# Kernel tuning notes

Hardware: AMD Instinct MI355X
Metric: run time of the kernel (lower is better)

Reference implementation:

```python
import math
import jax
import jax.numpy as jnp
from jax import lax

D_MODEL = 2048
BATCH = 2
SEQ = 4096
DEPTH = 4

GRID_W = 64
CTX_LEN = 256
N_MOD = 9
FFN_RES = 0.5
D_FF = 5632
RMS_EPS = 1e-6
LN_EPS = 1e-5

D_MIX = D_MODEL
GROUP_W = D_MIX // 4

N_HEADS = 8
N_KV_HEADS = 2
HEAD_DIM = GROUP_W // N_HEADS
WINDOW = 128
BLOCK = 128
ROPE_BASE = 10000.0
NEG_INF = -1e30

SSM_H = 16
SSM_G = GROUP_W // SSM_H
SSM_P = 64
DT_MIN = 1e-3
DT_MAX = 1e-1
LAMBDA_RE_MAX = -1e-4

CONV_K = 31

FFT_HEADS = 4

KV_W = N_KV_HEADS * HEAD_DIM
K_OFF = 0
V_OFF = K_OFF + KV_W
SSM_OFF = V_OFF + KV_W
Q_OFF = SSM_OFF + GROUP_W
CONV_OFF = Q_OFF + GROUP_W
FFT_OFF = CONV_OFF + 2 * GROUP_W
D_IN = FFT_OFF + GROUP_W
CTX_COLS = Q_OFF


def _rms_norm(x, g):
    xf = x.astype(jnp.float32)
    y = xf * lax.rsqrt(jnp.mean(xf * xf, axis=-1, keepdims=True) + RMS_EPS)
    return (y * g.astype(jnp.float32)).astype(x.dtype)


def _layer_norm(x, g, b):
    xf = x.astype(jnp.float32)
    mu = jnp.mean(xf, axis=-1, keepdims=True)
    var = jnp.mean(jnp.square(xf - mu), axis=-1, keepdims=True)
    y = (xf - mu) * lax.rsqrt(var + LN_EPS)
    return (y * g.astype(jnp.float32) + b.astype(jnp.float32)).astype(x.dtype)


def _swiglu(h, wi, wo):
    gt, up = jnp.split(h @ wi, 2, axis=-1)
    return (jax.nn.silu(gt) * up) @ wo


def _ffn_sublayer(s, mod, k, g_pre, g_post, wi, wo):
    shift, scale, gate = mod[3 * k], mod[3 * k + 1], mod[3 * k + 2]
    h = _rms_norm(s, g_pre) * (1 + scale) + shift
    return s + FFN_RES * gate * _rms_norm(_swiglu(h, wi, wo), g_post)


def _rope_1d(x, pos):
    half = x.shape[-1] // 2
    inv = ROPE_BASE ** (-jnp.arange(half, dtype=jnp.float32) / half)
    ang = pos.astype(jnp.float32)[:, None] * inv[None, :]
    cos = jnp.cos(ang)[:, None, :]
    sin = jnp.sin(ang)[:, None, :]
    xf = x.astype(jnp.float32)
    x1, x2 = xf[..., :half], xf[..., half:]
    return jnp.concatenate([x1 * cos - x2 * sin, x2 * cos + x1 * sin], axis=-1).astype(x.dtype)


def _axial_rope(x, row, col):
    r = x.shape[-1] // 2
    return jnp.concatenate([_rope_1d(x[..., :r], row), _rope_1d(x[..., r:], col)], axis=-1)


def _window_attention(q, k, v, kc, vc, sink):
    bsz, L = q.shape[0], q.shape[1]
    C = kc.shape[1]
    nb = L // BLOCK
    grp = N_HEADS // N_KV_HEADS
    scale = HEAD_DIM ** -0.5
    qb = q.reshape(bsz, nb, BLOCK, N_KV_HEADS, grp, HEAD_DIM)

    def band(t):
        tp = jnp.pad(t, ((0, 0), (BLOCK, BLOCK), (0, 0), (0, 0)))
        tp = tp.reshape(bsz, nb + 2, BLOCK, N_KV_HEADS, HEAD_DIM)
        return jnp.concatenate([tp[:, :-2], tp[:, 1:-1], tp[:, 2:]], axis=2)

    kb, vb = band(k), band(v)
    s_loc = jnp.einsum('bnqkgd,bnskd->bnkgqs', qb, kb, preferred_element_type=jnp.float32) * scale
    qpos = jnp.arange(nb)[:, None, None] * BLOCK + jnp.arange(BLOCK)[None, :, None]
    kpos = jnp.arange(nb)[:, None, None] * BLOCK - BLOCK + jnp.arange(3 * BLOCK)[None, None, :]
    valid = (jnp.abs(qpos - kpos) <= WINDOW) & (kpos >= 0) & (kpos < L)
    s_loc = jnp.where(valid[None, :, None, None], s_loc, NEG_INF)
    s_ctx = jnp.einsum('bnqkgd,bckd->bnkgqc', qb, kc, preferred_element_type=jnp.float32) * scale
    s_sink = jnp.broadcast_to(
        sink.astype(jnp.float32).reshape(N_KV_HEADS, grp)[None, None, :, :, None, None],
        s_loc.shape[:-1] + (1,))
    p = jax.nn.softmax(jnp.concatenate([s_loc, s_ctx, s_sink], axis=-1), axis=-1)
    n_loc = 3 * BLOCK
    p_loc = p[..., :n_loc].astype(vb.dtype)
    p_ctx = p[..., n_loc:n_loc + C].astype(vc.dtype)
    o = (jnp.einsum('bnkgqs,bnskd->bnqkgd', p_loc, vb)
         + jnp.einsum('bnkgqc,bckd->bnqkgd', p_ctx, vc))
    return o.reshape(bsz, L, N_HEADS * HEAD_DIM)


def _ctx_attention(qc, kc, vc, sink):
    bsz, C = qc.shape[0], qc.shape[1]
    grp = N_HEADS // N_KV_HEADS
    qg = qc.reshape(bsz, C, N_KV_HEADS, grp, HEAD_DIM)
    s = jnp.einsum('bqkgd,bskd->bkgqs', qg, kc, preferred_element_type=jnp.float32) * HEAD_DIM ** -0.5
    s_sink = jnp.broadcast_to(
        sink.astype(jnp.float32).reshape(N_KV_HEADS, grp)[None, :, :, None, None], s.shape[:-1] + (1,))
    p = jax.nn.softmax(jnp.concatenate([s, s_sink], axis=-1), axis=-1)[..., :C].astype(vc.dtype)
    o = jnp.einsum('bkgqs,bskd->bqkgd', p, vc)
    return o.reshape(bsz, C, N_HEADS * HEAD_DIM)


def _ssm_discretize(lam_re, lam_im, log_dt, b_re, b_im):
    lr = jnp.minimum(lam_re.astype(jnp.float32), LAMBDA_RE_MAX)
    li = lam_im.astype(jnp.float32)
    dt = jnp.exp(log_dt.astype(jnp.float32))[:, None]
    mag = jnp.exp(lr * dt)
    a_re = mag * jnp.cos(li * dt)
    a_im = mag * jnp.sin(li * dt)
    den = lr * lr + li * li
    nr = a_re - 1.0
    coef_re = ((nr * lr + a_im * li) / den)[..., None]
    coef_im = ((a_im * lr - nr * li) / den)[..., None]
    br = b_re.astype(jnp.float32)
    bi = b_im.astype(jnp.float32)
    return a_re, a_im, coef_re * br - coef_im * bi, coef_re * bi + coef_im * br


def _scan_combine(e1, e2):
    a1r, a1i, b1r, b1i = e1
    a2r, a2i, b2r, b2i = e2
    return (a2r * a1r - a2i * a1i, a2r * a1i + a2i * a1r,
            a2r * b1r - a2i * b1i + b2r, a2r * b1i + a2i * b1r + b2i)


def _complex_scan(a_re, a_im, bu_re, bu_im, h0_re, h0_im, reverse):
    if h0_re is not None:
        first = -1 if reverse else 0
        bu_re = bu_re.at[:, first].add(a_re * h0_re - a_im * h0_im)
        bu_im = bu_im.at[:, first].add(a_re * h0_im + a_im * h0_re)
    ar = jnp.broadcast_to(a_re, bu_re.shape)
    ai = jnp.broadcast_to(a_im, bu_im.shape)
    _, _, h_re, h_im = lax.associative_scan(_scan_combine, (ar, ai, bu_re, bu_im), reverse=reverse, axis=1)
    return h_re, h_im


def _ssm_drive(u, bb_re, bb_im):
    return jnp.einsum('blgh,gph->blgp', u, bb_re), jnp.einsum('blgh,gph->blgp', u, bb_im)


def _ssm_readout(h_re, h_im, c_re, c_im):
    return jnp.einsum('blgp,ghp->blgh', h_re, c_re) - jnp.einsum('blgp,ghp->blgh', h_im, c_im)


def _ssm_glu(y, w, b):
    y = jax.nn.gelu(y)
    return y * jax.nn.sigmoid(y @ w.astype(jnp.float32) + b.astype(jnp.float32))


def _ssm_branch(u, uc, need_ctx, lam_re, lam_im, log_dt, b_re, b_im, c_re, c_im, d_skip, glu_w, glu_b):
    bsz, L = u.shape[0], u.shape[1]
    C = uc.shape[1]
    ul = u.astype(jnp.float32).reshape(bsz, L, SSM_G, SSM_H)
    ucg = uc.astype(jnp.float32).reshape(bsz, C, SSM_G, SSM_H)
    dsk = d_skip.astype(jnp.float32).reshape(SSM_G, SSM_H)
    y_l = dsk * ul
    y_c = dsk * ucg if need_ctx else None
    for dr, reverse in enumerate((False, True)):
        a_re, a_im, bb_re, bb_im = _ssm_discretize(lam_re[dr], lam_im[dr], log_dt[dr], b_re[dr], b_im[dr])
        cr = c_re[dr].astype(jnp.float32)
        ci = c_im[dr].astype(jnp.float32)
        bc_re, bc_im = _ssm_drive(ucg, bb_re, bb_im)
        hc_re, hc_im = _complex_scan(a_re, a_im, bc_re, bc_im, None, None, reverse)
        fin = 0 if reverse else -1
        bl_re, bl_im = _ssm_drive(ul, bb_re, bb_im)
        hl_re, hl_im = _complex_scan(a_re, a_im, bl_re, bl_im, hc_re[:, fin], hc_im[:, fin], reverse)
        y_l = y_l + _ssm_readout(hl_re, hl_im, cr, ci)
        if need_ctx:
            y_c = y_c + _ssm_readout(hc_re, hc_im, cr, ci)
    out_l = _ssm_glu(y_l.reshape(bsz, L, GROUP_W), glu_w, glu_b).astype(u.dtype)
    out_c = _ssm_glu(y_c.reshape(bsz, C, GROUP_W), glu_w, glu_b).astype(uc.dtype) if need_ctx else None
    return out_l, out_c


def _conv_branch(p, conv_w, conv_b, ln_g, ln_b):
    val, gt = jnp.split(p, 2, axis=-1)
    h = val * jax.nn.sigmoid(gt)
    h = lax.conv_general_dilated(
        h, conv_w.astype(h.dtype)[:, None, :], window_strides=(1,),
        padding=[(CONV_K // 2, CONV_K // 2)], dimension_numbers=('NWC', 'WIO', 'NWC'),
        feature_group_count=GROUP_W) + conv_b
    return jax.nn.silu(_layer_norm(h, ln_g, ln_b))


def _fourier_branch(p):
    bsz, L = p.shape[0], p.shape[1]
    f = p.astype(jnp.float32).reshape(bsz, L, FFT_HEADS, GROUP_W // FFT_HEADS)
    f = jnp.fft.fft2(f, axes=(1, 3), norm='ortho').real
    return f.reshape(bsz, L, GROUP_W).astype(p.dtype)


def _mixer(h, hc, row, col, need_ctx, w_in, w_out, sink, lam_re, lam_im, log_dt, b_re, b_im,
           c_re, c_im, d_skip, glu_w, glu_b, conv_w, conv_b, ln_g, ln_b):
    bsz, L = h.shape[0], h.shape[1]
    C = hc.shape[1]
    p = h @ w_in
    pc = hc @ (w_in if need_ctx else w_in[:, :CTX_COLS])
    q = _axial_rope(p[..., Q_OFF:CONV_OFF].reshape(bsz, L, N_HEADS, HEAD_DIM), row, col)
    k = _axial_rope(p[..., K_OFF:V_OFF].reshape(bsz, L, N_KV_HEADS, HEAD_DIM), row, col)
    v = p[..., V_OFF:SSM_OFF].reshape(bsz, L, N_KV_HEADS, HEAD_DIM)
    kc = pc[..., K_OFF:V_OFF].reshape(bsz, C, N_KV_HEADS, HEAD_DIM)
    vc = pc[..., V_OFF:SSM_OFF].reshape(bsz, C, N_KV_HEADS, HEAD_DIM)
    att = _window_attention(q, k, v, kc, vc, sink)
    ssm_l, ssm_c = _ssm_branch(p[..., SSM_OFF:Q_OFF], pc[..., SSM_OFF:Q_OFF], need_ctx, lam_re, lam_im,
                               log_dt, b_re, b_im, c_re, c_im, d_skip, glu_w, glu_b)
    conv_l = _conv_branch(p[..., CONV_OFF:FFT_OFF], conv_w, conv_b, ln_g, ln_b)
    fft_l = _fourier_branch(p[..., FFT_OFF:D_IN])
    out = jnp.concatenate([att, ssm_l, conv_l, fft_l], axis=-1) @ w_out
    if not need_ctx:
        return out, None
    qc = pc[..., Q_OFF:CONV_OFF].reshape(bsz, C, N_HEADS, HEAD_DIM)
    att_c = _ctx_attention(qc, kc, vc, sink)
    conv_c = _conv_branch(pc[..., CONV_OFF:FFT_OFF], conv_w, conv_b, ln_g, ln_b)
    fft_c = _fourier_branch(pc[..., FFT_OFF:D_IN])
    out_c = jnp.concatenate([att_c, ssm_c, conv_c, fft_c], axis=-1) @ w_out
    return out, out_c


def setup_inputs(seed: int = 0) -> dict:
# ... rest of the reference not shown
```

## Files before the change

### kernel.hip

```cpp
#include <hip/hip_runtime.h>
#include <cstdio>
#include <cstdint>
namespace pg8 {
#define PG8_LAS __attribute__((address_space(3)))
typedef unsigned short bf16_t;
typedef short bf16x8 __attribute__((ext_vector_type(8)));
typedef float f32x4 __attribute__((ext_vector_type(4)));
typedef unsigned u32x4 __attribute__((ext_vector_type(4)));
constexpr int BM = 256, BK = 64, HALF = 128, HTB = HALF * BK * 2  , STAGE_BYTES = 8 * HTB, NXCD = 8, WGM = 8;

__host__ __device__ __forceinline__ int lds_byte(int r, int c) { const int st = (r >> 4) * 2 + (c >> 5), rr = r & 15, cc = c & 31, ob = rr * 64 + cc * 2; return st * 1024 + (ob ^ (((ob >> 9) & 1) << 5)); }
__host__ __device__ __forceinline__ void stage_rc(int b, int& R, int& C) { const int st = b / 1024, sb = b % 1024, swz = sb ^ (((sb >> 9) & 1) << 5); R = (st >> 1) * 16 + swz / 64; C = (st & 1) * 32 + (swz % 64) / 2; }
__host__ __device__ __forceinline__ int perm32(int rho) { const int n = rho >> 4, i = rho & 15; return 8 * (i >> 2) + 4 * n + (i & 3); }

struct Unit { int pm, pn, k0, nt, ks; };
struct Gemm { const bf16_t* A; const bf16_t* Bt; int M, N, K; };

struct StaticOrder {
    int nM, nN, nwg, G, c, ntf;
    __host__ __device__ void init(int M, int N, int K, int G_, int c_) { nM = M / BM; nN = N / BM; nwg = nM * nN; G = G_; c = c_; ntf = K / BK; }
    __host__ __device__ __forceinline__ bool next(int i, Unit& u) const {
        const long L = (long)i * G + c; if (L >= nwg) return false;
        int wgid = (int)L; { const int q = nwg / NXCD, r = nwg % NXCD, xcd = wgid % NXCD, off = wgid / NXCD; wgid = (xcd < r ? xcd * (q + 1) : r * (q + 1) + (xcd - r) * q) + off; }
        const int nig = WGM * nN, gid = wgid / nig, fm = gid * WGM, gsz = (nM - fm) < WGM ? (nM - fm) : WGM;
// ... 303 lines not shown
constexpr size_t MiB = 1u << 20;
constexpr size_t WS_CTL = 0, CTL_ZERO_BYTES = 1 * MiB;
constexpr size_t WS_MOD = 1 * MiB;
constexpr size_t WS_ROPE = 2 * MiB;
constexpr size_t WS_TW = WS_ROPE + 65536;
constexpr size_t WS_SSMA = WS_ROPE + 131072;
constexpr size_t WS_SSMBB = 3 * MiB;
constexpr size_t WS_SSMCT = 5 * MiB;
constexpr size_t WS_WFOLD = 7 * MiB;
constexpr size_t WS_MODP = 23 * MiB;
constexpr size_t WS_WI = 50 * MiB;
constexpr size_t WS_WO = WS_WI + 352 * MiB;
constexpr size_t WS_WIN = WS_WO + 176 * MiB;
constexpr size_t WS_WOUT = WS_WIN + 44 * MiB;
constexpr size_t WS_X = WS_WOUT + 32 * MiB;
constexpr size_t WS_H = WS_X + 68 * MiB;
constexpr size_t WS_ACT = WS_H + 34 * MiB;
constexpr size_t WS_Y = WS_ACT + 94 * MiB;
constexpr size_t WS_P = WS_Y + 68 * MiB;
constexpr size_t WS_CAT = WS_P + 47 * MiB;
constexpr size_t WS_SSMWS = WS_CAT + 34 * MiB;
constexpr size_t WS_SSMWY = WS_SSMWS + 16 * MiB;
constexpr size_t WS_SSMS = WS_SSMWY + 32 * MiB;
constexpr size_t WS_HIN = WS_SSMS + 17 * MiB;
constexpr size_t WS_YG = WS_HIN + 9 * MiB;
constexpr size_t WS_GLUW = WS_YG + 9 * MiB;
constexpr size_t WS_A16 = WS_GLUW + 2 * MiB;
constexpr size_t WS_YP = WS_A16 + 1 * MiB;
constexpr size_t WS_COMB = WS_YP + 44 * MiB;
constexpr size_t WS_END = WS_COMB + 1 * MiB;
constexpr int NCR = R / 16;
constexpr int CW_CONVQ = 10240, CW_DONE = 12288;
constexpr int CW_QUEUE = 8192;
constexpr int CW_BAR = 4096;

constexpr int RING_BYTES = 131072;
constexpr int MISC_OFF = 147456 - 256;
constexpr int LDS_BYTES = 147456;

#define GAS __attribute__((address_space(1)))
#define LAS __attribute__((address_space(3)))
typedef unsigned short bf16;
typedef unsigned v4u __attribute__((ext_vector_type(4)));
typedef unsigned v2u __attribute__((ext_vector_type(2)));
typedef float f32x4 __attribute__((ext_vector_type(4)));
typedef float f32x2 __attribute__((ext_vector_type(2)));
#define LDS_WAIT() asm volatile("s_waitcnt lgkmcnt(0)" ::: "memory")
#define VM_WAIT() asm volatile("s_waitcnt vmcnt(0)" ::: "memory")
typedef float f32x2cv __attribute__((ext_vector_type(2))); typedef __bf16 bf16x2cv __attribute__((ext_vector_type(2)));
__device__ __forceinline__ unsigned pk2(float lo, float hi) { const f32x2cv v = {lo, hi}; return __builtin_bit_cast(unsigned, __builtin_convertvector(v, bf16x2cv)); }
// ... 132 lines not shown
        t.src = AR.in[I_GLUW] + (size_t)L * 512 * 512 + (size_t)(kb * 64) * 512 + nb * 64; t.dst = (bf16*)(ws + WS_GLUW) + (size_t)L * 512 * 512 + (size_t)(nb * 64) * 512 + kb * 64; t.ldw = 512; t.K = 512; return; }
    r -= CV_GLU;
    { const int kb = r / 8, nb = r % 8;
        t.src = (const float*)(ws + WS_WFOLD) + (size_t)L * DM * 512 + (size_t)(kb * 64) * 512 + nb * 64; t.dst = (bf16*)(ws + WS_WIN) + (size_t)L * DIN * DM + (size_t)(FFT_OFF + nb * 64) * DM + kb * 64; t.ldw = 512; t.K = DM; }
}
__device__ __forceinline__ void bg_static(Frame& F, const Args& AR, int L, int first, int n, int stride) {
    __syncthreads();
    LAS float* scr = (LAS float*)(F.lds + F.wave * TR_WAVE_BYTES);
    int it = first, left = n;
    if (left <= 0 || it >= CV_ITEMS) return;
    TrItem cur; conv_decode(AR, F.ws, L, it * 8 + F.wave, cur); f32x4 va[16]; tr_load(cur, va, F.lane);
#pragma unroll 1
    for (;;) {
        const int nx = it + stride; const bool more = left > 1 && nx < CV_ITEMS;
        TrItem nxt = cur; f32x4 vb[16];
        if (more) { conv_decode(AR, F.ws, L, nx * 8 + F.wave, nxt); tr_load(nxt, vb, F.lane); }
        tr_store(cur, va, scr, F.lane);
        if (!more) break;
#pragma unroll
        for (int i = 0; i < 16; ++i) va[i] = vb[i];
        cur = nxt; it = nx; --left;
    }
}
constexpr int BG_UP = 8, BG_IN = 7, BG_DN = 1, BG_OUT = 1, BG_CA = 3;
constexpr int BGB_UP1 = 0, BGB_UP2 = BGB_UP1 + 40 * BG_UP, BGB_IN = BGB_UP2 + 40 * BG_UP, BGB_DN1 = BGB_IN + 138 * BG_IN, BGB_DN2 = BGB_DN1 + 80 * BG_DN, BGB_OUT = BGB_DN2 + 80 * BG_DN,
              BGB_CA = BGB_OUT + 192 * BG_OUT, BGB_REST = BGB_CA + 128 * BG_CA;
static_assert(BGB_REST <= CV_ITEMS, "background item map");
__device__ __forceinline__ void bg_site(Frame& F, const Args& AR, int L, int base, int c0, int n) {
    if (F.G == 256 && F.bid >= c0) bg_static(F, AR, L, base + (F.bid - c0) * n, n, 1);
}
__device__ __forceinline__ void bg_drain(Frame& F, const Args& AR, int L) {
    const int base = F.G == 256 ? BGB_REST : 0;
    bg_static(F, AR, L, base + F.bid, (CV_ITEMS - base - F.bid + F.G - 1) / F.G, F.G);
}

__device__ __forceinline__ void p0a(Frame& F, const Args& AR) {
    unsigned char* ws = F.ws;
    const int gw = F.bid * NWAVES + F.wave, NGW = F.G * NWAVES;
    const int gt = F.bid * NTHR + F.tid, NGT = F.G * NTHR;
    {
        float* rope = (float*)(ws + WS_ROPE);
        for (int i = gt; i < 64 * 16; i += NGT) { const int pos = i >> 4, j = i & 15;
            const double inv = exp(-(double)j * (9.210340371976184 / 16.0)); const double t = (double)pos * inv * 0.15915494309189535; const double fr = t - rint(t);
            rope[2 * i] = (float)cospi(2.0 * fr); rope[2 * i + 1] = (float)sinpi(2.0 * fr); }
        float* tw = (float*)(ws + WS_TW);
        for (int i = gt; i < 4096; i += NGT) { const double fr = (double)i / 4096.0; tw[2 * i] = (float)cospi(2.0 * fr); tw[2 * i + 1] = (float)(-sinpi(2.0 * fr)); }
        float* sa = (float*)(ws + WS_SSMA); float* sbb = (float*)(ws + WS_SSMBB);
        for (int i = gt; i < DEPTH * 2 * 32 * 64; i += NGT) {
            const int ldg = i >> 6;
            const double lr = fmin((double)AR.in[I_LAMRE][i], -1e-4), li = (double)AR.in[I_LAMIM][i], dt = exp((double)AR.in[I_LOGDT][ldg]);
            const double mag = exp(lr * dt); const double t = li * dt * 0.15915494309189535; const double fr = t - rint(t);
            const double are = mag * cospi(2.0 * fr), aim = mag * sinpi(2.0 * fr);
            const double den = lr * lr + li * li, nr = are - 1.0;
            const double cre = (nr * lr + aim * li) / den, cim = (aim * lr - nr * li) / den;
            sa[2 * i] = (float)are; sa[2 * i + 1] = (float)aim;
            { const double mag16 = exp(lr * dt * 16.0); const double t16 = li * dt * 16.0 * 0.15915494309189535; const double f16 = t16 - rint(t16);
              float* a16 = (float*)(ws + WS_A16); a16[2 * i] = (float)(mag16 * cospi(2.0 * f16)); a16[2 * i + 1] = (float)(mag16 * sinpi(2.0 * f16)); }
            for (int h = 0; h < 16; ++h) { const double br = (double)AR.in[I_BRE][(size_t)i * 16 + h], bi = (double)AR.in[I_BIM][(size_t)i * 16 + h];
                sbb[((size_t)i * 16 + h) * 2] = (float)(cre * br - cim * bi); sbb[((size_t)i * 16 + h) * 2 + 1] = (float)(cre * bi + cim * br); }
        }
        float* sct = (float*)(ws + WS_SSMCT);
        for (int i = gt; i < DEPTH * 2 * 64 * 512; i += NGT) { const int ch = i & 511, p = (i >> 9) & 63, ld = i >> 15;
            const size_t src = ((size_t)ld * 512 + ch) * 64 + p; sct[2 * (size_t)i] = AR.in[I_CRE][src]; sct[2 * (size_t)i + 1] = AR.in[I_CIM][src]; }
    }
    {
        LAS float* sv = (LAS float*)F.lds;
        for (int i = F.tid; i < 3 * DM; i += NTHR) { const int v = i / DM, d = i % DM; const float c = v < 2 ? AR.in[I_C][v * DM + d] : AR.in[I_CCTX][d]; sv[i] = c * sigmoidf_(c); }
        __syncthreads();
        float* modp = (float*)(ws + WS_MODP);
        constexpr int DCH = DM / MOD_CHUNKS;
        for (int it = F.bid; it < DEPTH * 9 * MOD_CHUNKS; it += F.G) {
            const int ch = it % MOD_CHUNKS, lj = it / MOD_CHUNKS, jg = lj % 9, l = lj / 9;
            const float* wp = AR.in[I_WMOD] + ((size_t)l * DM + (size_t)ch * DCH) * MODW + jg * 2048 + F.tid * 4;
            f32x4 a0 = {0.f, 0.f, 0.f, 0.f}, a1 = a0, a2 = a0;
#pragma unroll 8
            for (int d = 0; d < DCH; ++d) { const f32x4 w = __builtin_nontemporal_load((const f32x4*)(wp + (size_t)d * MODW)); const int dd = ch * DCH + d;
                a0 += w * sv[dd]; a1 += w * sv[DM + dd]; a2 += w * sv[2 * DM + dd]; }
            float* o = modp + ((size_t)(ch * DEPTH + l) * 3) * MODW + jg * 2048 + F.tid * 4;
            *(f32x4*)(o) = a0; *(f32x4*)(o + MODW) = a1; *(f32x4*)(o + 2 * MODW) = a2;
        }
// ... 184 lines not shown
            for (int j = 0; j < 8; ++j) { const f32x4 hv = x[j] * rs * vs[j] + vh[j];
                v2u o; o.x = pk2(hv.x, hv.y); o.y = pk2(hv.z, hv.w); if (NT_H) __builtin_nontemporal_store(o, (v2u*)(H + (size_t)r * DM + 4 * F.lane + 256 * j)); else *(v2u*)(H + (size_t)r * DM + 4 * F.lane + 256 * j) = o; }
        }
    }
}

typedef short bf16x8v __attribute__((ext_vector_type(8)));
template <int K> __device__ __forceinline__ void wave_bfrags(const bf16* Bt, int kb, bf16x8v (&bfr)[8][2], int lane) {
    const int fr = lane & 15, fq = lane >> 4;
#pragma unroll
    for (int ks = 0; ks < 8; ++ks)
#pragma unroll
        for (int n = 0; n < 2; ++n) bfr[ks][n] = *(const bf16x8v*)(Bt + (size_t)(n * 16 + fr) * K + kb * 256 + ks * 32 + 8 * fq);
}
template <int K, int MT> __device__ __forceinline__ void wave_mma_batch(const LAS unsigned char* a_lds, int lda, int kb, const bf16x8v (&bfr)[8][2], f32x4 (&acc)[MT][2], int lane) {
    const int fr = lane & 15, fq = lane >> 4;
#pragma unroll
    for (int ks = 0; ks < 8; ++ks)
#pragma unroll
        for (int m = 0; m < MT; ++m) { const bf16x8v af = *(const LAS bf16x8v*)(a_lds + (m * 16 + fr) * lda + (kb * 256 + ks * 32 + 8 * fq) * 2);
#pragma unroll
            for (int n = 0; n < 2; ++n) acc[m][n] = __builtin_amdgcn_mfma_f32_16x16x32_bf16(bfr[ks][n], af, acc[m][n], 0, 0, 0); }
}
template <int PH, int MT> __device__ __forceinline__ void ssm_gemm_rows(Frame& F, const Args& AR, int l, int g, int row0) {
    constexpr int K = PH ? 512 : 256, LDA = K * 2 + 16, NROW = 16 * MT;
    const bf16* P = (const bf16*)(F.ws + WS_P);
    LAS unsigned char* at = F.lds;
    const bf16* Bt = (PH ? (const bf16*)(F.ws + WS_SSMWY) + (size_t)(l * 32 + g) * 256 * 512 : (const bf16*)(F.ws + WS_SSMWS) + (size_t)(l * 32 + g) * 256 * 256) + (size_t)(F.wave * 32) * K;
    bf16x8v b0[8][2];
    wave_bfrags<K>(Bt, 0, b0, F.lane);
    __syncthreads();
    for (int idx = F.tid; idx < NROW * 32; idx += NTHR) { const int piece = idx & 1, tok = (idx >> 1) & 15, row = idx >> 5, cr = row0 + row;
        v4u v = {0u, 0u, 0u, 0u}; if (cr < NCR) v = *(const v4u*)(P + (size_t)(cr * 16 + tok) * DIN + SSM_OFF + g * 16 + piece * 8);
        *(LAS v4u*)(at + row * LDA + (tok * 16 + piece * 8) * 2) = v; }
    if (PH) { const bf16* HIN = (const bf16*)(F.ws + WS_HIN);
        for (int idx = F.tid; idx < NROW * 32; idx += NTHR) { const int pc = idx & 31, row = idx >> 5, cr = row0 + row;
            v4u v = {0u, 0u, 0u, 0u}; if (cr < NCR) v = *(const v4u*)(HIN + ((size_t)cr * 32 + g) * 256 + pc * 8);
            *(LAS v4u*)(at + row * LDA + 512 + pc * 16) = v; } }
    __syncthreads();
    f32x4 acc[MT][2];
#pragma unroll
    for (int m = 0; m < MT; ++m)
#pragma unroll
        for (int n = 0; n < 2; ++n) acc[m][n] = (f32x4){0.f, 0.f, 0.f, 0.f};
    if (PH) { bf16x8v b1[8][2]; wave_bfrags<K>(Bt, 1, b1, F.lane); wave_mma_batch<K, MT>(at, LDA, 0, b0, acc, F.lane); wave_mma_batch<K, MT>(at, LDA, 1, b1, acc, F.lane); }
    else wave_mma_batch<K, MT>(at, LDA, 0, b0, acc, F.lane);
    const int fr = F.lane & 15, fq = F.lane >> 4;
#pragma unroll
    for (int m = 0; m < MT; ++m) { const int cr = row0 + m * 16 + fr;
        if (cr < NCR) {
#pragma unroll
            for (int n = 0; n < 2; ++n) { const int col = F.wave * 32 + n * 16 + 4 * fq;
                if (PH == 0) *(f32x4*)((float*)(F.ws + WS_SSMS) + ((size_t)cr * 32 + g) * 256 + col) = acc[m][n];
                else { const int i = col >> 4, hp = col & 15; float yv[4];
#pragma unroll
                    for (int j = 0; j < 4; ++j) { const float y = acc[m][n][j]; const float z = 0.7978845608028654f * (y + 0.044715f * y * y * y);
                        const float th = 1.0f - 2.0f * __builtin_amdgcn_rcpf(1.0f + __expf(2.0f * z)); yv[j] = 0.5f * y * (1.0f + th); }
                    v2u o; o.x = pk2(yv[0], yv[1]); o.y = pk2(yv[2], yv[3]);
                    *(v2u*)((bf16*)(F.ws + WS_YG) + (size_t)(cr * 16 + i) * 512 + g * 16 + hp) = o; } } } }
}
template <int PH> __device__ __forceinline__ void ssm_gemm_item(Frame& F, const Args& AR, int l, int item) { ssm_gemm_rows<PH, 4>(F, AR, l, item & 31, (item >> 5) * 64); }
__device__ __forceinline__ void glu_item(Frame& F, const Args& AR, int l, int item) {
    constexpr int K = 512, LDA = K * 2 + 16, NROW = 68, MT = 5;
    const int half = item & 1, row0 = (item >> 1) * NROW;
    const bf16* YG = (const bf16*)(F.ws + WS_YG); bf16* CAT = (bf16*)(F.ws + WS_CAT);
    LAS unsigned char* at = F.lds;
    const int colw = half * 256 + F.wave * 32;
    const bf16* Bt = (const bf16*)(F.ws + WS_GLUW) + (size_t)l * 512 * 512 + (size_t)colw * K;
    bf16x8v b0[8][2];
    wave_bfrags<K>(Bt, 0, b0, F.lane);
    __syncthreads();
    for (int idx = F.tid; idx < 80 * 64; idx += NTHR) { const int pc = idx & 63, row = idx >> 6;
        v4u v = {0u, 0u, 0u, 0u}; if (row < NROW) v = *(const v4u*)(YG + (size_t)(row0 + row) * 512 + pc * 8);
        *(LAS v4u*)(at + row * LDA + pc * 16) = v; }
    __syncthreads();
    f32x4 acc[MT][2];
#pragma unroll
    for (int m = 0; m < MT; ++m)
#pragma unroll
        for (int n = 0; n < 2; ++n) acc[m][n] = (f32x4){0.f, 0.f, 0.f, 0.f};
    { bf16x8v b1[8][2]; wave_bfrags<K>(Bt, 1, b1, F.lane); wave_mma_batch<K, MT>(at, LDA, 0, b0, acc, F.lane); wave_mma_batch<K, MT>(at, LDA, 1, b1, acc, F.lane); }
    const int fr = F.lane & 15, fq = F.lane >> 4;
#pragma unroll
    for (int n = 0; n < 2; ++n) { const int col = colw + n * 16 + 4 * fq; const f32x4 bias = *(const f32x4*)(AR.in[I_GLUB] + l * 512 + col);
#pragma unroll
        for (int m = 0; m < MT; ++m) { const int row = m * 16 + fr;
            if (row < NROW) { const v2u yw = *(const LAS v2u*)(at + row * LDA + col * 2); const f32x4 z = acc[m][n] + bias;
                const float o0 = bflo(yw.x) * sigmoidf_(z.x), o1 = bfhi(yw.x) * sigmoidf_(z.y), o2 = bflo(yw.y) * sigmoidf_(z.z), o3 = bfhi(yw.y) * sigmoidf_(z.w);
                v2u o; o.x = pk2(o0, o1); o.y = pk2(o2, o3); *(v2u*)(CAT + (size_t)(row0 + row) * DM + 512 + col) = o; } } }
}
__device__ __forceinline__ int carry_row(int dir, int b, int step) {
    return dir == 0 ? (step < 16 ? 512 + b * 16 + step : b * 256 + (step - 16)) : (step < 16 ? 512 + b * 16 + (15 - step) : b * 256 + (255 - (step - 16)));
}
__device__ __forceinline__ void ssm_carry_task(Frame& F, int l, int task) {
    const int dir = task & 1, g = (task >> 1) & 31, b = task >> 6, p = F.lane, w = F.wave;
    const float* S = (const float*)(F.ws + WS_SSMS); bf16* HIN = (bf16*)(F.ws + WS_HIN);
    LAS float* ex = (LAS float*)F.lds;
    const f32x2 a = *(const f32x2*)((const float*)(F.ws + WS_A16) + ((size_t)((l * 2 + dir) * 32 + g) * 64 + p) * 2);
    const size_t soff = (size_t)g * 256 + dir * 128 + p;
    float sr[34], si[34];
#pragma unroll
    for (int i = 0; i < 34; ++i) { const float* sp = S + (size_t)carry_row(dir, b, 34 * w + i) * 32 * 256 + soff; sr[i] = sp[0]; si[i] = sp[64]; }
    float hr = 0.f, hi = 0.f;
#pragma unroll
    for (int i = 0; i < 34; ++i) { const float nr = a.x * hr - a.y * hi + sr[i], ni = a.x * hi + a.y * hr + si[i]; hr = nr; hi = ni; }
    __syncthreads();
    ex[(w * 64 + p) * 2] = hr; ex[(w * 64 + p) * 2 + 1] = hi;
    float pr = 1.f, pi = 0.f;
#pragma unroll 1
    for (int i = 0; i < 34; ++i) { const float nr = pr * a.x - pi * a.y, ni = pr * a.y + pi * a.x; pr = nr; pi = ni; }
    __syncthreads();
    hr = 0.f; hi = 0.f;
    for (int ww = 0; ww < w; ++ww) { const float er = ex[(ww * 64 + p) * 2], ei = ex[(ww * 64 + p) * 2 + 1]; const float nr = pr * hr - pi * hi + er, ni = pr * hi + pi * hr + ei; hr = nr; hi = ni; }
#pragma unroll
    for (int i = 0; i < 34; ++i) { bf16* hp = HIN + (size_t)carry_row(dir, b, 34 * w + i) * 32 * 256 + soff; hp[0] = (bf16)f2bf(hr); hp[64] = (bf16)f2bf(hi);
        const float nr = a.x * hr - a.y * hi + sr[i], ni = a.x * hi + a.y * hr + si[i]; hr = nr; hi = ni; }
}
typedef float f32x16 __attribute__((ext_vector_type(16)));
constexpr int AT_ROW = 144, AT_KB = 64 * AT_ROW, AT_BUF = 2 * AT_KB;
__device__ __forceinline__ int crow16(int r, int hi) { return (r & 3) + 8 * (r >> 2) + 4 * hi; }
__device__ __forceinline__ void unpack8(const v4u w, float (&x)[8]) { x[0] = bflo(w.x); x[1] = bfhi(w.x); x[2] = bflo(w.y); x[3] = bfhi(w.y); x[4] = bflo(w.z); x[5] = bfhi(w.z); x[6] = bflo(w.w); x[7] = bfhi(w.w); }
__device__ __forceinline__ void attn_item_mfma(Frame& F, const Args& AR, int l, int item) {
    const bf16* P = (const bf16*)(F.ws + WS_P); bf16* CAT = (bf16*)(F.ws + WS_CAT); const float* rope = (const float*)(F.ws + WS_ROPE);
    const bool latent = item < 256;
    int b, kv, n, hq;
    if (latent) { hq = item & 1; n = (item >> 1) & 31; kv = (item >> 6) & 1; b = item >> 7; } else { const int c = item - 256; hq = c & 1; n = (c >> 1) & 1; kv = (c >> 2) & 1; b = c >> 3; }
    const int g = F.wave >> 1, wq = F.wave & 1, h = kv * 4 + g, r32 = F.lane & 31, hi = F.lane >> 5;
    constexpr float C2 = 0.125f * 1.4426950408889634f;
    const int qq = 32 * wq + r32;
    const int qpos = n * 128 + 64 * hq + qq;
    const int qrow = latent ? b * SEQ + qpos : R_LAT + b * CTXL + qpos;
    bf16x8v qf[4];
    {
        const bf16* qp = P + (size_t)qrow * DIN + Q_OFF + h * 64 + 8 * hi;
        float x[4][8];
#pragma unroll
        for (int ks = 0; ks < 4; ++ks) unpack8(*(const v4u*)(qp + 16 * ks), x[ks]);
        if (latent) {
#pragma unroll
// ... 228 lines not shown
#pragma unroll
                for (int p0 = 0; p0 < 4; ++p0) { const int idx = j + TP * (p1 + 4 * p0), mi = (N - idx) & (N - 1); const f32x2 zr = bufA[mi + (mi >> 4)], z = xa[4 * p1 + p0];
                    xa[4 * p1 + p0] = (f32x2){(z.x + zr.x) * 0.5f, (z.y + zr.y) * 0.5f}; } }
        __syncthreads();
    }
#pragma unroll
    for (int p1 = 0; p1 < 4; ++p1)
#pragma unroll
        for (int p0 = 0; p0 < 4; ++p0) { const int idx = j + TP * (p1 + 4 * p0), mi = (N - idx) & (N - 1); const f32x2 za = xa[4 * p1 + p0], zb = xb[4 * p1 + p0];
            bf16* orow = CAT + (size_t)(rbase + idx) * DM + 1536 + 128 * h; bf16* mrow = CAT + (size_t)(rbase + mi) * DM + 1536 + 128 * h;
            if (special) { orow[0] = (bf16)f2bf(za.x * norm); orow[64] = (bf16)f2bf(za.y * norm); orow[1] = (bf16)f2bf(zb.x * norm); mrow[127] = (bf16)f2bf(zb.x * norm); }
            else { *(unsigned*)(orow + mA) = pk2(za.x * norm, zb.x * norm); mrow[128 - mA] = (bf16)f2bf(za.x * norm); mrow[127 - mA] = (bf16)f2bf(zb.x * norm); } }
}
#ifndef UP_ALIGN
#define UP_ALIGN true
#endif
#ifndef UP_SP2
#define UP_SP2 true
#endif

#ifndef NLAYER_RUN
#define NLAYER_RUN DEPTH
#endif
constexpr int N_PRO = 3, PH_PER_LAYER = 13, N_PHASES = N_PRO + DEPTH * PH_PER_LAYER;

__device__ __forceinline__ void ffn_up(Frame& F, int lf, int skip_epi) {
    pg8::Gemm g{(const bf16*)(F.ws + WS_H), (const bf16*)(F.ws + WS_WI) + (size_t)lf * 2 * DFF * DM, R, 2 * DFF, DM}; pg8::StaticOrderT<R, 2 * DFF, DM> S; S.init(F.G, F.bid);
    pg8::EpiSwiglu E{(bf16*)(F.ws + WS_ACT), DFF, skip_epi};
    pg8::gemm_phase<pg8::EpiSwiglu, pg8::StaticOrderT<R, 2 * DFF, DM>, UP_ALIGN, UP_SP2, DM>(F.lds, g, S, E);
}
template <int K, int NS> __device__ __forceinline__ void gemm_to_y(Frame& F, const bf16* A, const bf16* Bt) {
    pg8::Gemm g{A, Bt, R, DM, K}; pg8::SplitTailOrder<K, NS> S; S.init(F.G, F.bid);
    pg8::EpiYSplit E{(bf16*)(F.ws + WS_Y), (float*)(F.ws + WS_YP), DM};
    pg8::gemm_phase<pg8::EpiYSplit, pg8::SplitTailOrder<K, NS>, true, true, K>(F.lds, g, S, E);
}

__global__ void __launch_bounds__(NTHR, 2) fwd_kernel(Args args) {
    extern __shared__ __attribute__((aligned(16))) unsigned char lds_raw[];
    Frame F;
    F.lds = (LAS unsigned char*)lds_raw;
    F.tid = threadIdx.x; F.lane = F.tid & 63; F.wave = __builtin_amdgcn_readfirstlane(F.tid >> 6);
    F.G = gridDim.x; F.bid = blockIdx.x;
    F.out = args.out; F.ws = args.ws;
    volatile LAS unsigned* MISC = (volatile LAS unsigned*)(F.lds + MISC_OFF);
    if (F.tid < 32) MISC[F.tid] = 0u;
    __syncthreads();
    unsigned* ctl = (unsigned*)(F.ws + WS_CTL);
// ... 26 lines not shown
#pragma unroll 1
    for (int l = 0; l < NLAYER_RUN; ++l) {
        PHASE(1, { ffn_up(F, l * 2 + 0, (PROBE_SKIPEPI && rep && lo == 0) ? 1 : 0); if (BG_CONV && l < DEPTH - 1) bg_site(F, args, l + 1, BGB_UP1, 216, BG_UP); })
        PHASE(2, { gemm_to_y<DFF, 11>(F, (const bf16*)(F.ws + WS_ACT), (const bf16*)(F.ws + WS_WO) + (size_t)(l * 2 + 0) * DM * DFF); if (BG_CONV && l < DEPTH - 1) bg_site(F, args, l + 1, BGB_DN1, 176, BG_DN); })
        PHASE(11, norm_phase(F, args, l == 0, true, 11, COMB + (size_t)(l * 3 + 0) * 9 * DM, rep ? 0.0f : 1.0f, true, false))
        PHASE(3, {
            pg8::Gemm g{(const bf16*)(F.ws + WS_H), (const bf16*)(F.ws + WS_WIN) + (size_t)l * DIN * DM, R, DIN, DM}; pg8::StaticOrderT<R, DIN, DM> S; S.init(F.G, F.bid);
            pg8::EpiBf16<0> E{(bf16*)(F.ws + WS_P), DIN, nullptr, 0, 0, 1.f};
            pg8::gemm_phase<pg8::EpiBf16<0>, pg8::StaticOrderT<R, DIN, DM>, true, true, DM>(F.lds, g, S, E);
            if (BG_CONV && l < DEPTH - 1) bg_site(F, args, l + 1, BGB_IN, 118, BG_IN);
        })
        PHASE(6, {
            constexpr int W_ATT = 272, W_CFFT = W_ATT + 8, W_FFT = W_CFFT + 128, W_CONV = W_FFT + R / 16, W_SG = W_CONV + 32 * 9, W_END = W_SG;
            unsigned* qhead = ctl + CW_QUEUE + 64 * (l + 4 * rep);
            int it = F.bid;
            unsigned nxt = 0u;
            if (F.tid == 0) nxt = __hip_atomic_fetch_add(qhead, 1u, __ATOMIC_RELAXED, __HIP_MEMORY_SCOPE_AGENT) + (unsigned)F.G;
            while (it < W_END) {
                { int t_ = threadIdx.x; asm volatile("" : "+v"(t_)); F.tid = t_; F.lane = t_ & 63; F.wave = __builtin_amdgcn_readfirstlane(t_ >> 6); }
                if (it < W_ATT) { _Pragma("unroll 1") for (int rr = 0; rr < (PROBE_DUP == 61 ? 2 : 1); ++rr) attn_item_mfma(F, args, l, it); }
                else if (it < W_CFFT) fft_item<8>(F, args, it - W_ATT);
                else if (it < W_FFT) { _Pragma("unroll 1") for (int rr = 0; rr < (PROBE_DUP == 62 ? 2 : 1); ++rr) fft_item<12>(F, args, it - W_CFFT); }
                else if (it < W_CONV) { _Pragma("unroll 1") for (int rr = 0; rr < (PROBE_DUP == 63 ? 2 : 1); ++rr) conv_tile_v1(F, args, l, it - W_FFT); }
                else { ssm_gemm_item<0>(F, args, l, it - W_CONV); if (PROBE_DUP == 64) ssm_gemm_item<0>(F, args, l, it - W_CONV); }
                if (threadIdx.x == 0) MISC[0] = nxt;
                __syncthreads();
                it = __builtin_amdgcn_readfirstlane((int)MISC[0]);
                if (threadIdx.x == 0 && it < W_END) nxt = __hip_atomic_fetch_add(qhead, 1u, __ATOMIC_RELAXED, __HIP_MEMORY_SCOPE_AGENT) + (unsigned)F.G;
            }
            __syncthreads();
        })
        PHASE(7, {
            for (int it = F.bid; it < 128; it += F.G) ssm_carry_task(F, l, it);
            __syncthreads();
            if (BG_CONV && l < DEPTH - 1) bg_site(F, args, l + 1, BGB_CA, 128, BG_CA);
        })
        PHASE(8, {
            for (int it = F.bid; it < 32 * 8; it += F.G) {
                const int g = it & 31, rt = it >> 5;
                if (rt < 7) ssm_gemm_rows<1, 4>(F, args, l, g, rt * 64); else ssm_gemm_rows<1, 6>(F, args, l, g, 448);
            }
            __syncthreads();
        })
        PHASE(9, {
            for (int it = F.bid; it < 256; it += F.G) glu_item(F, args, l, it);
            __syncthreads();
        })
        PHASE(4, { gemm_to_y<DM, 4>(F, (const bf16*)(F.ws + WS_CAT), (const bf16*)(F.ws + WS_WOUT) + (size_t)l * DM * DM); if (BG_CONV && l < DEPTH - 1) bg_site(F, args, l + 1, BGB_OUT, 64, BG_OUT); })
        PHASE(11, norm_phase(F, args, false, true, 4, COMB + (size_t)(l * 3 + 1) * 9 * DM, rep ? 0.0f : 1.0f, true, false))
        PHASE(1, { ffn_up(F, l * 2 + 1, (PROBE_SKIPEPI && rep && lo == 0) ? 1 : 0); if (BG_CONV && l < DEPTH - 1) bg_site(F, args, l + 1, BGB_UP2, 216, BG_UP); })
        PHASE(2, { gemm_to_y<DFF, 11>(F, (const bf16*)(F.ws + WS_ACT), (const bf16*)(F.ws + WS_WO) + (size_t)(l * 2 + 1) * DM * DFF); if (BG_CONV && l < DEPTH - 1) bg_site(F, args, l + 1, BGB_DN2, 176, BG_DN); })
        PHASE(11, {
            const bool last = (l == DEPTH - 1);
            if (BG_CONV && !last) bg_drain(F, args, l + 1);
            norm_phase(F, args, false, true, 11, COMB + (size_t)(l * 3 + 2) * 9 * DM, rep ? 0.0f : 1.0f, !last, last);
        })
    }
}
// ... 29 lines not shown
```

Baseline: 6.481 ms.

## Fuse SSM carry scan into chunk-state GEMM and drop the separate carry phase

Removes the standalone SSM carry phase (and its grid-wide barrier) by computing the local intra-tile scan inside the state GEMM item and writing per-tile end states. The Y-phase GEMM then combines the cross-tile carries using precomputed powers of the decay (A^k table built in the prologue) and adds them to the local states before the output GEMM. This trades one phase, its barrier and the bf16 HIN round trip for extra per-item LDS work, larger prologue tables and some redundant carry recomputation per Y tile. Background conv items previously scheduled at the carry site are reassigned.

```diff
diff --git a/kernel.hip b/kernel.hip
--- a/kernel.hip
+++ b/kernel.hip
@@ -349,10 +349,11 @@
 constexpr size_t WS_SSMWS = WS_CAT + 34 * MiB;
 constexpr size_t WS_SSMWY = WS_SSMWS + 16 * MiB;
 constexpr size_t WS_SSMS = WS_SSMWY + 32 * MiB;
-constexpr size_t WS_HIN = WS_SSMS + 17 * MiB;
-constexpr size_t WS_YG = WS_HIN + 9 * MiB;
+constexpr size_t WS_POW = WS_SSMS + 17 * MiB;
+constexpr size_t WS_YG = WS_POW + 9 * MiB;
 constexpr size_t WS_GLUW = WS_YG + 9 * MiB;
 constexpr size_t WS_A16 = WS_GLUW + 2 * MiB;
+constexpr size_t WS_ET = WS_A16 + 256 * 1024;
 constexpr size_t WS_YP = WS_A16 + 1 * MiB;
 constexpr size_t WS_COMB = WS_YP + 44 * MiB;
 constexpr size_t WS_END = WS_COMB + 1 * MiB;
@@ -531,7 +532,7 @@
         cur = nxt; it = nx; --left;
     }
 }
-constexpr int BG_UP = 8, BG_IN = 7, BG_DN = 1, BG_OUT = 1, BG_CA = 3;
+constexpr int BG_UP = 8, BG_IN = 7, BG_DN = 1, BG_OUT = 1, BG_CA = 0;
 constexpr int BGB_UP1 = 0, BGB_UP2 = BGB_UP1 + 40 * BG_UP, BGB_IN = BGB_UP2 + 40 * BG_UP, BGB_DN1 = BGB_IN + 138 * BG_IN, BGB_DN2 = BGB_DN1 + 80 * BG_DN, BGB_OUT = BGB_DN2 + 80 * BG_DN,
               BGB_CA = BGB_OUT + 192 * BG_OUT, BGB_REST = BGB_CA + 128 * BG_CA;
 static_assert(BGB_REST <= CV_ITEMS, "background item map");
@@ -564,7 +565,11 @@
             const double cre = (nr * lr + aim * li) / den, cim = (aim * lr - nr * li) / den;
             sa[2 * i] = (float)are; sa[2 * i + 1] = (float)aim;
             { const double mag16 = exp(lr * dt * 16.0); const double t16 = li * dt * 16.0 * 0.15915494309189535; const double f16 = t16 - rint(t16);
-              float* a16 = (float*)(ws + WS_A16); a16[2 * i] = (float)(mag16 * cospi(2.0 * f16)); a16[2 * i + 1] = (float)(mag16 * sinpi(2.0 * f16)); }
+              const double ar16 = mag16 * cospi(2.0 * f16), ai16 = mag16 * sinpi(2.0 * f16);
+              float* a16 = (float*)(ws + WS_A16); a16[2 * i] = (float)ar16; a16[2 * i + 1] = (float)ai16;
+              float* pw = (float*)(ws + WS_POW) + ((size_t)ldg * 65 * 64 + (i & 63)) * 2;
+              double pr = 1.0, pi = 0.0;
+              for (int k = 0; k <= 64; ++k) { pw[(size_t)k * 128] = (float)pr; pw[(size_t)k * 128 + 1] = (float)pi; const double nr = pr * ar16 - pi * ai16, ni = pr * ai16 + pi * ar16; pr = nr; pi = ni; } }
             for (int h = 0; h < 16; ++h) { const double br = (double)AR.in[I_BRE][(size_t)i * 16 + h], bi = (double)AR.in[I_BIM][(size_t)i * 16 + h];
                 sbb[((size_t)i * 16 + h) * 2] = (float)(cre * br - cim * bi); sbb[((size_t)i * 16 + h) * 2 + 1] = (float)(cre * bi + cim * br); }
         }
@@ -795,44 +800,117 @@
 #pragma unroll
             for (int n = 0; n < 2; ++n) acc[m][n] = __builtin_amdgcn_mfma_f32_16x16x32_bf16(bfr[ks][n], af, acc[m][n], 0, 0, 0); }
 }
-template <int PH, int MT> __device__ __forceinline__ void ssm_gemm_rows(Frame& F, const Args& AR, int l, int g, int row0) {
-    constexpr int K = PH ? 512 : 256, LDA = K * 2 + 16, NROW = 16 * MT;
+__device__ __forceinline__ void ssm_sgemm_item(Frame& F, const Args& AR, int l, int item) {
+    constexpr int K = 256, LDA = K * 2 + 16, MT = 4, NROW = 64, SL_OFF = 36864, SLD = 260, EX_OFF = 104448;
+    const int g = item & 31, rt = item >> 5, row0 = rt * 64;
     const bf16* P = (const bf16*)(F.ws + WS_P);
     LAS unsigned char* at = F.lds;
-    const bf16* Bt = (PH ? (const bf16*)(F.ws + WS_SSMWY) + (size_t)(l * 32 + g) * 256 * 512 : (const bf16*)(F.ws + WS_SSMWS) + (size_t)(l * 32 + g) * 256 * 256) + (size_t)(F.wave * 32) * K;
+    LAS float* sl = (LAS float*)(F.lds + SL_OFF); LAS float* ex = (LAS float*)(F.lds + EX_OFF);
+    const bf16* Bt = (const bf16*)(F.ws + WS_SSMWS) + (size_t)(l * 32 + g) * 256 * 256 + (size_t)(F.wave * 32) * K;
     bf16x8v b0[8][2];
     wave_bfrags<K>(Bt, 0, b0, F.lane);
     __syncthreads();
     for (int idx = F.tid; idx < NROW * 32; idx += NTHR) { const int piece = idx & 1, tok = (idx >> 1) & 15, row = idx >> 5, cr = row0 + row;
         v4u v = {0u, 0u, 0u, 0u}; if (cr < NCR) v = *(const v4u*)(P + (size_t)(cr * 16 + tok) * DIN + SSM_OFF + g * 16 + piece * 8);
         *(LAS v4u*)(at + row * LDA + (tok * 16 + piece * 8) * 2) = v; }
-    if (PH) { const bf16* HIN = (const bf16*)(F.ws + WS_HIN);
-        for (int idx = F.tid; idx < NROW * 32; idx += NTHR) { const int pc = idx & 31, row = idx >> 5, cr = row0 + row;
-            v4u v = {0u, 0u, 0u, 0u}; if (cr < NCR) v = *(const v4u*)(HIN + ((size_t)cr * 32 + g) * 256 + pc * 8);
-            *(LAS v4u*)(at + row * LDA + 512 + pc * 16) = v; } }
     __syncthreads();
     f32x4 acc[MT][2];
 #pragma unroll
     for (int m = 0; m < MT; ++m)
 #pragma unroll
         for (int n = 0; n < 2; ++n) acc[m][n] = (f32x4){0.f, 0.f, 0.f, 0.f};
-    if (PH) { bf16x8v b1[8][2]; wave_bfrags<K>(Bt, 1, b1, F.lane); wave_mma_batch<K, MT>(at, LDA, 0, b0, acc, F.lane); wave_mma_batch<K, MT>(at, LDA, 1, b1, acc, F.lane); }
-    else wave_mma_batch<K, MT>(at, LDA, 0, b0, acc, F.lane);
+    wave_mma_batch<K, MT>(at, LDA, 0, b0, acc, F.lane);
+    { const int fr = F.lane & 15, fq = F.lane >> 4;
+#pragma unroll
+      for (int m = 0; m < MT; ++m)
+#pragma unroll
+        for (int n = 0; n < 2; ++n) *(LAS f32x4*)(sl + (m * 16 + fr) * SLD + F.wave * 32 + n * 16 + 4 * fq) = acc[m][n]; }
+    __syncthreads();
+    const int dir = F.wave & 1, cpos = F.wave >> 1, sub = dir ? 3 - cpos : cpos, p = F.lane;
+    const f32x2 a = *(const f32x2*)((const float*)(F.ws + WS_A16) + ((size_t)((l * 2 + dir) * 32 + g) * 64 + p) * 2);
+    float sr[16], si[16];
+#pragma unroll
+    for (int i = 0; i < 16; ++i) { const int row = sub * 16 + (dir ? 15 - i : i); sr[i] = sl[row * SLD + dir * 128 + p]; si[i] = sl[row * SLD + dir * 128 + 64 + p]; }
+    float hr = 0.f, hi = 0.f;
+#pragma unroll
+    for (int i = 0; i < 16; ++i) { const float nr = a.x * hr - a.y * hi + sr[i], ni = a.x * hi + a.y * hr + si[i]; hr = nr; hi = ni; }
+    ex[(F.wave * 64 + p) * 2] = hr; ex[(F.wave * 64 + p) * 2 + 1] = hi;
+    float pr = a.x, pi = a.y;
+#pragma unroll
+    for (int i = 0; i < 4; ++i) { const float nr = pr * pr - pi * pi, ni = 2.0f * pr * pi; pr = nr; pi = ni; }
+    __syncthreads();
+    hr = 0.f; hi = 0.f;
+    if (rt < 8) for (int c = 0; c < cpos; ++c) { const int ww = (c << 1) | dir; const float er = ex[(ww * 64 + p) * 2], ei = ex[(ww * 64 + p) * 2 + 1];
+        const float nr = pr * hr - pi * hi + er, ni = pr * hi + pi * hr + ei; hr = nr; hi = ni; }
+    const bool valid = rt < 8 || sub < 2;
+    float* HL = (float*)(F.ws + WS_SSMS) + (size_t)g * 256 + dir * 128 + p;
+#pragma unroll
+    for (int i = 0; i < 16; ++i) { const int cr = row0 + sub * 16 + (dir ? 15 - i : i);
+        if (valid) { HL[(size_t)cr * 8192] = hr; HL[(size_t)cr * 8192 + 64] = hi; }
+        const float nr = a.x * hr - a.y * hi + sr[i], ni = a.x * hi + a.y * hr + si[i]; hr = nr; hi = ni; }
+    float* ET = (float*)(F.ws + WS_ET) + (size_t)g * 256 + dir * 128 + p;
+    if (rt < 8) { if (cpos == 3) { ET[(size_t)rt * 8192] = hr; ET[(size_t)rt * 8192 + 64] = hi; } }
+    else if (sub < 2) { ET[(size_t)(8 + sub) * 8192] = hr; ET[(size_t)(8 + sub) * 8192 + 64] = hi; }
+}
+template <int PH, int MT> __device__ __forceinline__ void ssm_gemm_rows(Frame& F, const Args& AR, int l, int g, int row0) {
+    static_assert(PH == 1, "Y phase only");
+    constexpr int K = 512, LDA = K * 2 + 16, NROW = 16 * MT, HS_OFF = 100352;
+    const bf16* P = (const bf16*)(F.ws + WS_P);
+    LAS unsigned char* at = F.lds; LAS float* hs = (LAS float*)(F.lds + HS_OFF);
+    const bf16* Bt = (const bf16*)(F.ws + WS_SSMWY) + (size_t)(l * 32 + g) * 256 * 512 + (size_t)(F.wave * 32) * K;
+    const float* POW = (const float*)(F.ws + WS_POW);
+    bf16x8v b0[8][2];
+    wave_bfrags<K>(Bt, 0, b0, F.lane);
+    __syncthreads();
+    if (F.tid < 128) { const int dir = F.tid >> 6, p = F.tid & 63, t = row0 >> 6, b = t >> 2, i = t & 3;
+        const float* ET = (const float*)(F.ws + WS_ET) + (size_t)g * 256 + dir * 128 + p;
+        const f32x2 a64 = *(const f32x2*)(POW + ((((size_t)(l * 2 + dir) * 32 + g) * 65 + 64) * 64 + p) * 2);
+        float hr = ET[(size_t)(8 + b) * 8192], hi = ET[(size_t)(8 + b) * 8192 + 64];
+        if (dir == 0) { for (int j = 0; j < i; ++j) { const float er = ET[(size_t)(4 * b + j) * 8192], ei = ET[(size_t)(4 * b + j) * 8192 + 64];
+                const float nr = a64.x * hr - a64.y * hi + er, ni = a64.x * hi + a64.y * hr + ei; hr = nr; hi = ni; } }
+        else { for (int j = 3; j > i; --j) { const float er = ET[(size_t)(4 * b + j) * 8192], ei = ET[(size_t)(4 * b + j) * 8192 + 64];
+                const float nr = a64.x * hr - a64.y * hi + er, ni = a64.x * hi + a64.y * hr + ei; hr = nr; hi = ni; } }
+        hs[F.tid * 2] = hr; hs[F.tid * 2 + 1] = hi; }
+    for (int idx = F.tid; idx < NROW * 32; idx += NTHR) { const int piece = idx & 1, tok = (idx >> 1) & 15, row = idx >> 5, cr = row0 + row;
+        v4u v = {0u, 0u, 0u, 0u}; if (cr < NCR) v = *(const v4u*)(P + (size_t)(cr * 16 + tok) * DIN + SSM_OFF + g * 16 + piece * 8);
+        *(LAS v4u*)(at + row * LDA + (tok * 16 + piece * 8) * 2) = v; }
+    __syncthreads();
+    { const float* HL = (const float*)(F.ws + WS_SSMS);
+        for (int idx = F.tid; idx < NROW * 16; idx += NTHR) { const int oct = idx & 7, dir = (idx >> 3) & 1, row = idx >> 4, cr = row0 + row;
+            const float* hl = HL + ((size_t)cr * 32 + g) * 256 + dir * 128 + oct * 8;
+            f32x4 r0 = *(const f32x4*)hl, r1 = *(const f32x4*)(hl + 4), i0 = *(const f32x4*)(hl + 64), i1 = *(const f32x4*)(hl + 68);
+            if (row < 64) { const int e = dir ? 63 - row : row;
+                const float* pw = POW + ((((size_t)(l * 2 + dir) * 32 + g) * 65 + e) * 64 + oct * 8) * 2;
+                const f32x4 w0 = *(const f32x4*)pw, w1 = *(const f32x4*)(pw + 4), w2 = *(const f32x4*)(pw + 8), w3 = *(const f32x4*)(pw + 12);
+                const LAS float* hp = hs + (dir * 64 + oct * 8) * 2;
+                const f32x4 h0 = *(const LAS f32x4*)hp, h1 = *(const LAS f32x4*)(hp + 4), h2 = *(const LAS f32x4*)(hp + 8), h3 = *(const LAS f32x4*)(hp + 12);
+                r0.x += w0.x * h0.x - w0.y * h0.y; i0.x += w0.x * h0.y + w0.y * h0.x;  r0.y += w0.z * h0.z - w0.w * h0.w; i0.y += w0.z * h0.w + w0.w * h0.z;
+                r0.z += w1.x * h1.x - w1.y * h1.y; i0.z += w1.x * h1.y + w1.y * h1.x;  r0.w += w1.z * h1.z - w1.w * h1.w; i0.w += w1.z * h1.w + w1.w * h1.z;
+                r1.x += w2.x * h2.x - w2.y * h2.y; i1.x += w2.x * h2.y + w2.y * h2.x;  r1.y += w2.z * h2.z - w2.w * h2.w; i1.y += w2.z * h2.w + w2.w * h2.z;
+                r1.z += w3.x * h3.x - w3.y * h3.y; i1.z += w3.x * h3.y + w3.y * h3.x;  r1.w += w3.z * h3.z - w3.w * h3.w; i1.w += w3.z * h3.w + w3.w * h3.z; }
+            v4u vr, vi; vr.x = pk2(r0.x, r0.y); vr.y = pk2(r0.z, r0.w); vr.z = pk2(r1.x, r1.y); vr.w = pk2(r1.z, r1.w);
+            vi.x = pk2(i0.x, i0.y); vi.y = pk2(i0.z, i0.w); vi.z = pk2(i1.x, i1.y); vi.w = pk2(i1.z, i1.w);
+            *(LAS v4u*)(at + row * LDA + 512 + (dir * 128 + oct * 8) * 2) = vr; *(LAS v4u*)(at + row * LDA + 512 + (dir * 128 + 64 + oct * 8) * 2) = vi; } }
+    __syncthreads();
+    f32x4 acc[MT][2];
+#pragma unroll
+    for (int m = 0; m < MT; ++m)
+#pragma unroll
+        for (int n = 0; n < 2; ++n) acc[m][n] = (f32x4){0.f, 0.f, 0.f, 0.f};
+    { bf16x8v b1[8][2]; wave_bfrags<K>(Bt, 1, b1, F.lane); wave_mma_batch<K, MT>(at, LDA, 0, b0, acc, F.lane); wave_mma_batch<K, MT>(at, LDA, 1, b1, acc, F.lane); }
     const int fr = F.lane & 15, fq = F.lane >> 4;
 #pragma unroll
     for (int m = 0; m < MT; ++m) { const int cr = row0 + m * 16 + fr;
         if (cr < NCR) {
 #pragma unroll
             for (int n = 0; n < 2; ++n) { const int col = F.wave * 32 + n * 16 + 4 * fq;
-                if (PH == 0) *(f32x4*)((float*)(F.ws + WS_SSMS) + ((size_t)cr * 32 + g) * 256 + col) = acc[m][n];
-                else { const int i = col >> 4, hp = col & 15; float yv[4];
-#pragma unroll
-                    for (int j = 0; j < 4; ++j) { const float y = acc[m][n][j]; const float z = 0.7978845608028654f * (y + 0.044715f * y * y * y);
-                        const float th = 1.0f - 2.0f * __builtin_amdgcn_rcpf(1.0f + __expf(2.0f * z)); yv[j] = 0.5f * y * (1.0f + th); }
-                    v2u o; o.x = pk2(yv[0], yv[1]); o.y = pk2(yv[2], yv[3]);
-                    *(v2u*)((bf16*)(F.ws + WS_YG) + (size_t)(cr * 16 + i) * 512 + g * 16 + hp) = o; } } } }
-}
-template <int PH> __device__ __forceinline__ void ssm_gemm_item(Frame& F, const Args& AR, int l, int item) { ssm_gemm_rows<PH, 4>(F, AR, l, item & 31, (item >> 5) * 64); }
+                const int i = col >> 4, hp = col & 15; float yv[4];
+#pragma unroll
+                for (int j = 0; j < 4; ++j) { const float y = acc[m][n][j]; const float z = 0.7978845608028654f * (y + 0.044715f * y * y * y);
+                    const float th = 1.0f - 2.0f * __builtin_amdgcn_rcpf(1.0f + __expf(2.0f * z)); yv[j] = 0.5f * y * (1.0f + th); }
+                v2u o; o.x = pk2(yv[0], yv[1]); o.y = pk2(yv[2], yv[3]);
+                *(v2u*)((bf16*)(F.ws + WS_YG) + (size_t)(cr * 16 + i) * 512 + g * 16 + hp) = o; } } }
+}
 __device__ __forceinline__ void glu_item(Frame& F, const Args& AR, int l, int item) {
     constexpr int K = 512, LDA = K * 2 + 16, NROW = 68, MT = 5;
     const int half = item & 1, row0 = (item >> 1) * NROW;
@@ -861,33 +939,6 @@
             if (row < NROW) { const v2u yw = *(const LAS v2u*)(at + row * LDA + col * 2); const f32x4 z = acc[m][n] + bias;
                 const float o0 = bflo(yw.x) * sigmoidf_(z.x), o1 = bfhi(yw.x) * sigmoidf_(z.y), o2 = bflo(yw.y) * sigmoidf_(z.z), o3 = bfhi(yw.y) * sigmoidf_(z.w);
                 v2u o; o.x = pk2(o0, o1); o.y = pk2(o2, o3); *(v2u*)(CAT + (size_t)(row0 + row) * DM + 512 + col) = o; } } }
-}
-__device__ __forceinline__ int carry_row(int dir, int b, int step) {
-    return dir == 0 ? (step < 16 ? 512 + b * 16 + step : b * 256 + (step - 16)) : (step < 16 ? 512 + b * 16 + (15 - step) : b * 256 + (255 - (step - 16)));
-}
-__device__ __forceinline__ void ssm_carry_task(Frame& F, int l, int task) {
-    const int dir = task & 1, g = (task >> 1) & 31, b = task >> 6, p = F.lane, w = F.wave;
-    const float* S = (const float*)(F.ws + WS_SSMS); bf16* HIN = (bf16*)(F.ws + WS_HIN);
-    LAS float* ex = (LAS float*)F.lds;
-    const f32x2 a = *(const f32x2*)((const float*)(F.ws + WS_A16) + ((size_t)((l * 2 + dir) * 32 + g) * 64 + p) * 2);
-    const size_t soff = (size_t)g * 256 + dir * 128 + p;
-    float sr[34], si[34];
-#pragma unroll
-    for (int i = 0; i < 34; ++i) { const float* sp = S + (size_t)carry_row(dir, b, 34 * w + i) * 32 * 256 + soff; sr[i] = sp[0]; si[i] = sp[64]; }
-    float hr = 0.f, hi = 0.f;
-#pragma unroll
-    for (int i = 0; i < 34; ++i) { const float nr = a.x * hr - a.y * hi + sr[i], ni = a.x * hi + a.y * hr + si[i]; hr = nr; hi = ni; }
-    __syncthreads();
-    ex[(w * 64 + p) * 2] = hr; ex[(w * 64 + p) * 2 + 1] = hi;
-    float pr = 1.f, pi = 0.f;
-#pragma unroll 1
-    for (int i = 0; i < 34; ++i) { const float nr = pr * a.x - pi * a.y, ni = pr * a.y + pi * a.x; pr = nr; pi = ni; }
-    __syncthreads();
-    hr = 0.f; hi = 0.f;
-    for (int ww = 0; ww < w; ++ww) { const float er = ex[(ww * 64 + p) * 2], ei = ex[(ww * 64 + p) * 2 + 1]; const float nr = pr * hr - pi * hi + er, ni = pr * hi + pi * hr + ei; hr = nr; hi = ni; }
-#pragma unroll
-    for (int i = 0; i < 34; ++i) { bf16* hp = HIN + (size_t)carry_row(dir, b, 34 * w + i) * 32 * 256 + soff; hp[0] = (bf16)f2bf(hr); hp[64] = (bf16)f2bf(hi);
-        const float nr = a.x * hr - a.y * hi + sr[i], ni = a.x * hi + a.y * hr + si[i]; hr = nr; hi = ni; }
 }
 typedef float f32x16 __attribute__((ext_vector_type(16)));
 constexpr int AT_ROW = 144, AT_KB = 64 * AT_ROW, AT_BUF = 2 * AT_KB;
@@ -1162,7 +1213,7 @@
 #ifndef NLAYER_RUN
 #define NLAYER_RUN DEPTH
 #endif
-constexpr int N_PRO = 3, PH_PER_LAYER = 13, N_PHASES = N_PRO + DEPTH * PH_PER_LAYER;
+constexpr int N_PRO = 3, PH_PER_LAYER = 12, N_PHASES = N_PRO + DEPTH * PH_PER_LAYER;
 
 __device__ __forceinline__ void ffn_up(Frame& F, int lf, int skip_epi) {
     pg8::Gemm g{(const bf16*)(F.ws + WS_H), (const bf16*)(F.ws + WS_WI) + (size_t)lf * 2 * DFF * DM, R, 2 * DFF, DM}; pg8::StaticOrderT<R, 2 * DFF, DM> S; S.init(F.G, F.bid);
@@ -1235,18 +1286,13 @@
                 else if (it < W_CFFT) fft_item<8>(F, args, it - W_ATT);
                 else if (it < W_FFT) { _Pragma("unroll 1") for (int rr = 0; rr < (PROBE_DUP == 62 ? 2 : 1); ++rr) fft_item<12>(F, args, it - W_CFFT); }
                 else if (it < W_CONV) { _Pragma("unroll 1") for (int rr = 0; rr < (PROBE_DUP == 63 ? 2 : 1); ++rr) conv_tile_v1(F, args, l, it - W_FFT); }
-                else { ssm_gemm_item<0>(F, args, l, it - W_CONV); if (PROBE_DUP == 64) ssm_gemm_item<0>(F, args, l, it - W_CONV); }
+                else { ssm_sgemm_item(F, args, l, it - W_CONV); if (PROBE_DUP == 64) ssm_sgemm_item(F, args, l, it - W_CONV); }
                 if (threadIdx.x == 0) MISC[0] = nxt;
                 __syncthreads();
                 it = __builtin_amdgcn_readfirstlane((int)MISC[0]);
                 if (threadIdx.x == 0 && it < W_END) nxt = __hip_atomic_fetch_add(qhead, 1u, __ATOMIC_RELAXED, __HIP_MEMORY_SCOPE_AGENT) + (unsigned)F.G;
             }
             __syncthreads();
-        })
-        PHASE(7, {
-            for (int it = F.bid; it < 128; it += F.G) ssm_carry_task(F, l, it);
-            __syncthreads();
-            if (BG_CONV && l < DEPTH - 1) bg_site(F, args, l + 1, BGB_CA, 128, BG_CA);
         })
         PHASE(8, {
             for (int it = F.bid; it < 32 * 8; it += F.G) {
```

New measurement: 6.434 ms. About the same (-0.7%).
